# Kernel tuning notes

Measured on AMD Instinct MI355X. Metric: run time of the kernel, lower is better.

Reference implementation:

```python
"""Hybrid bidirectional encoder block (1 layer): parallel head groups (Hymba-style) of a
bidirectional Mamba-2 SSD mixer and a multi-scale PoolFormer-style pooling mixer. Both read the
same RMS-normalised input through ONE combined input projection and share ONE output projection.
This is followed by a gated conv-MLP channel mixer. Sandwich RMSNorm wraps every sub-layer, and a
Gemma-3n-style per-layer input embedding is added last.

Inputs:  x (BATCH, SEQ, D_MODEL) float32, p (DEPTH, BATCH, SEQ, 256) float32, plus per-layer
         parameters stacked along a leading DEPTH axis.
Output:  (BATCH, SEQ, D_MODEL)
"""
import jax, jax.numpy as jnp
from jax import lax
import numpy as np

D_MODEL = 2048
BATCH = 1
SEQ = 8192
DEPTH = 1

D_MIX = D_MODEL
D_SSD = D_MIX // 2
SSD_HEAD_DIM = 64
SSD_HEADS = D_SSD // SSD_HEAD_DIM
SSD_GROUPS = 2
SSD_HEADS_PER_GROUP = SSD_HEADS // SSD_GROUPS
SSD_STATE = 128
SSD_CONV = 5
SSD_CHUNK = 128
SSD_CONV_DIM = D_SSD + 2 * SSD_GROUPS * SSD_STATE
D_POOL = D_MIX - D_SSD
POOL_WINDOWS = (2, 4, 8, 16)
POOL_GROUPS = len(POOL_WINDOWS)
POOL_GROUP_DIM = D_POOL // POOL_GROUPS
D_IN_PROJ = D_SSD + SSD_CONV_DIM + 2 * SSD_HEADS + D_POOL
D_FF = 5632
FFN_CONV = 3
D_PLE = 256
EPS = 1e-6


F32 = jnp.float32


def rmsnorm(x, g):
    xf = x.astype(F32)
    y = xf * lax.rsqrt(jnp.mean(xf * xf, axis=-1, keepdims=True) + EPS)
    return (y * g.astype(F32)).astype(x.dtype)


def dwconv_centred(u, w, bias):
    """Depthwise centred conv over positions. u (b,L,C), w (K,C) with K odd, bias (C,)."""
    k = w.shape[0]
    L = u.shape[1]
    half = k // 2
    up = jnp.pad(u, ((0, 0), (half, half), (0, 0)))
    wf = w.astype(u.dtype)
    y = up[:, 0:L] * wf[0]
    for j in range(1, k):
        y = y + up[:, j:j + L] * wf[j]
    return y + bias.astype(u.dtype)


def ssd_scan(xs, dt, a, bm, cm):
    """Chunked Mamba-2 SSD scan (one direction, left-to-right).
    xs (b,L,g,e,p), dt (b,L,g,e) > 0, a (g,e) < 0, bm/cm (b,L,g,n). Returns (b,L,g,e,p) f32."""
    b, L, g, e, pdim = xs.shape
    n = bm.shape[-1]
    c = L // SSD_CHUNK
    q = SSD_CHUNK
    xdt = (xs.astype(F32) * dt[..., None]).reshape(b, c, q, g, e, pdim)
    da = jnp.moveaxis((dt * a).reshape(b, c, q, g, e), 2, -1)
    acum = jnp.cumsum(da, axis=-1)
    bmc = bm.astype(F32).reshape(b, c, q, g, n)
    cmc = cm.astype(F32).reshape(b, c, q, g, n)
    causal = jnp.tril(jnp.ones((q, q), dtype=bool))
    seg = acum[..., :, None] - acum[..., None, :]
    decay = jnp.exp(jnp.where(causal, seg, -jnp.inf))
    cb = jnp.einsum("bclgn,bcsgn->bcgls", cmc, bmc)
    y_diag = jnp.einsum("bcgls,bcgels,bcsgep->bclgep", cb, decay, xdt)
    decay_to_end = jnp.exp(acum[..., -1:] - acum)
    states = jnp.einsum("bclgn,bcgel,bclgep->bcgepn", bmc, decay_to_end, xdt)
    chunk_decay = jnp.exp(acum[..., -1])

    def step(h, inp):
        s, d = inp
        return h * d[..., None, None] + s, h

    h0 = jnp.zeros((b, g, e, pdim, n), F32)
    _, h_in = lax.scan(step, h0, (jnp.moveaxis(states, 1, 0), jnp.moveaxis(chunk_decay, 1, 0)))
    h_in = jnp.moveaxis(h_in, 0, 1)
    y_off = jnp.einsum("bclgn,bcgepn,bcgel->bclgep", cmc, h_in, jnp.exp(acum))
    return (y_diag + y_off).reshape(b, L, g, e, pdim)


def ssd_mixer(z, xbc, dt_raw, conv_w, conv_b, dt_bias, a_log, d_skip, norm_w):
    """Bidirectional Mamba-2 SSD head group. z (b,L,D_SSD), xbc (b,L,SSD_CONV_DIM), dt_raw (b,L,2H)."""
    b, L, _ = z.shape
    G, E = SSD_GROUPS, SSD_HEADS_PER_GROUP
    xbc = jax.nn.silu(dwconv_centred(xbc, conv_w, conv_b))
    xs, bm, cm = jnp.split(xbc, [D_SSD, D_SSD + G * SSD_STATE], axis=-1)
    xs = xs.reshape(b, L, G, E, SSD_HEAD_DIM)
    bm = bm.reshape(b, L, G, SSD_STATE)
    cm = cm.reshape(b, L, G, SSD_STATE)
    dt = jax.nn.softplus(dt_raw.astype(F32).reshape(b, L, 2, SSD_HEADS) + dt_bias.astype(F32))
    dt = dt.reshape(b, L, 2, G, E)
    a = (-jnp.exp(a_log.astype(F32))).reshape(2, G, E)
    flip = lambda t: jnp.flip(t, axis=1)
    y_fwd = ssd_scan(xs, dt[:, :, 0], a[0], bm, cm)
    y_bwd = flip(ssd_scan(flip(xs), flip(dt[:, :, 1]), a[1], flip(bm), flip(cm)))
    y = y_fwd + y_bwd + xs.astype(F32) * d_skip.astype(F32).reshape(G, E)[:, :, None]
    y = y.reshape(b, L, D_SSD) * jax.nn.silu(z.astype(F32))
    y = y.reshape(b, L, G, D_SSD // G)
    y = y * lax.rsqrt(jnp.mean(y * y, axis=-1, keepdims=True) + EPS)
    return (y.reshape(b, L, D_SSD) * norm_w.astype(F32)).astype(z.dtype)


def pool_mixer(u, w, scale):
    """Multi-scale centred mean pooling minus identity, per-group linear map, per-channel scale.
    u (b,L,D_POOL), w (POOL_GROUPS, cg, cg), scale (D_POOL,)."""
    b, L, _ = u.shape
    uf = u.astype(F32).reshape(b, L, POOL_GROUPS, POOL_GROUP_DIM)
    cs = jnp.concatenate([jnp.zeros((b, 1, POOL_GROUPS, POOL_GROUP_DIM), F32),
                          jnp.cumsum(uf, axis=1)], axis=1)
    t = jnp.arange(L)
    means = []
    for gi, k in enumerate(POOL_WINDOWS):
        lo = jnp.clip(t - k // 2, 0, L)
        hi = jnp.clip(t + (k - k // 2), 0, L)
        csg = cs[:, :, gi]
        cnt = (hi - lo).astype(F32)[None, :, None]
        means.append((csg[:, hi] - csg[:, lo]) / cnt)
    mixed = jnp.stack(means, axis=2) - uf
    y = jnp.einsum("blgc,gcd->blgd", mixed, w.astype(F32))
    return (y.reshape(b, L, D_POOL) * scale.astype(F32)).astype(u.dtype)


def conv_glu(hn, w_up, conv_w, conv_b, w_down):
    up = hn @ w_up
    gate, val = jnp.split(up, 2, axis=-1)
    gate = dwconv_centred(gate, conv_w, conv_b)
    return (jax.nn.gelu(gate, approximate=True) * val) @ w_down


def setup_inputs(seed: int = 0) -> dict:
    key = jax.random.key(seed)
    ks = jax.random.split(key, 24)
    nrm = lambda k, shape, s: jax.random.normal(k, shape, F32) * s
    gain = lambda k: 1.0 + 0.02 * jax.random.normal(k, (DEPTH, D_MODEL), F32)
    dt0 = jnp.exp(jax.random.uniform(ks[6], (DEPTH, 2, SSD_HEADS), F32,
                                     np.log(1e-3).astype(np.float32), np.log(1e-1).astype(np.float32)))
    dt_bias = dt0 + jnp.log(-jnp.expm1(-dt0))
    return {
        "x": jax.random.normal(ks[0], (BATCH, SEQ, D_MODEL), F32),
        "p": jax.random.normal(ks[1], (DEPTH, BATCH, SEQ, D_PLE), F32),
        "mix_norm_pre": gain(ks[2]),
        "mix_norm_post": gain(ks[3]),
        "w_in": nrm(ks[4], (DEPTH, D_MODEL, D_IN_PROJ), D_MODEL ** -0.5),
        "ssd_conv_w": nrm(ks[5], (DEPTH, SSD_CONV, SSD_CONV_DIM), SSD_CONV ** -0.5),
        "ssd_conv_b": nrm(ks[7], (DEPTH, SSD_CONV_DIM), 0.02),
        "ssd_dt_bias": dt_bias,
        "ssd_a_log": jnp.log(jax.random.uniform(ks[8], (DEPTH, 2, SSD_HEADS), F32, 1.0, 16.0)),
        "ssd_d": 1.0 + 0.1 * jax.random.normal(ks[9], (DEPTH, SSD_HEADS), F32),
        "ssd_norm": 1.0 + 0.02 * jax.random.normal(ks[10], (DEPTH, D_SSD), F32),
        "pool_w": nrm(ks[11], (DEPTH, POOL_GROUPS, POOL_GROUP_DIM, POOL_GROUP_DIM), POOL_GROUP_DIM ** -0.5),
        "pool_scale": 1.0 + 0.1 * jax.random.normal(ks[12], (DEPTH, D_POOL), F32),
        "w_out": nrm(ks[13], (DEPTH, D_MIX, D_MODEL), D_MIX ** -0.5),
        "ffn_norm_pre": gain(ks[14]),
        "ffn_norm_post": gain(ks[15]),
        "w_ffn_up": nrm(ks[16], (DEPTH, D_MODEL, 2 * D_FF), D_MODEL ** -0.5),
        "ffn_conv_w": nrm(ks[17], (DEPTH, FFN_CONV, D_FF), FFN_CONV ** -0.5),
        "ffn_conv_b": nrm(ks[18], (DEPTH, D_FF), 0.02),
        "w_ffn_down": nrm(ks[19], (DEPTH, D_FF, D_MODEL), D_FF ** -0.5),
        "ple_norm_pre": gain(ks[20]),
        "w_ple_gate": nrm(ks[21], (DEPTH, D_MODEL, D_MODEL), D_MODEL ** -0.5),
        "w_ple": nrm(ks[22], (DEPTH, D_PLE, D_MODEL), D_PLE ** -0.5),
        "ple_norm_post": gain(ks[23]),
    }


def reference(x, p, mix_norm_pre, mix_norm_post, w_in, ssd_conv_w, ssd_conv_b, ssd_dt_bias,
              ssd_a_log, ssd_d, ssd_norm, pool_w, pool_scale, w_out, ffn_norm_pre, ffn_norm_post,
              w_ffn_up, ffn_conv_w, ffn_conv_b, w_ffn_down, ple_norm_pre, w_ple_gate, w_ple,
              ple_norm_post):
    h = x
    split_at = [D_SSD, D_SSD + SSD_CONV_DIM, D_SSD + SSD_CONV_DIM + 2 * SSD_HEADS]
    for i in range(DEPTH):
        hn = rmsnorm(h, mix_norm_pre[i])
        proj = hn @ w_in[i]
        z, xbc, dt_raw, u = jnp.split(proj, split_at, axis=-1)
        y_ssd = ssd_mixer(z, xbc, dt_raw, ssd_conv_w[i], ssd_conv_b[i], ssd_dt_bias[i],
                          ssd_a_log[i], ssd_d[i], ssd_norm[i])
        y_pool = pool_mixer(u, pool_w[i], pool_scale[i])
        mix = jnp.concatenate([y_ssd, y_pool], axis=-1) @ w_out[i]
        h = h + rmsnorm(mix, mix_norm_post[i])
        hn = rmsnorm(h, ffn_norm_pre[i])
        ff = conv_glu(hn, w_ffn_up[i], ffn_conv_w[i], ffn_conv_b[i], w_ffn_down[i])
        h = h + rmsnorm(ff, ffn_norm_post[i])
        gate = jax.nn.sigmoid(rmsnorm(h, ple_norm_pre[i]) @ w_ple_gate[i])
        h = h + rmsnorm(gate * (p[i] @ w_ple[i]), ple_norm_post[i])
    return h
```

## Files before the change

kernel.hip:

```cpp
#include <hip/hip_runtime.h>
#include <hip/hip_cooperative_groups.h>
#include <cstdio>
#include <cstdint>
namespace cg = cooperative_groups;

namespace pg8 {
#define PG8_LAS __attribute__((address_space(3)))
typedef unsigned short bf16_t;
typedef short bf16x8 __attribute__((ext_vector_type(8)));
typedef float f32x4 __attribute__((ext_vector_type(4)));
typedef unsigned u32x4 __attribute__((ext_vector_type(4)));
typedef unsigned u32x2 __attribute__((ext_vector_type(2)));
constexpr int BM = 256, BK = 64, HALF = 128, HTB = HALF * BK * 2  , STAGE_BYTES = 8 * HTB, NXCD = 8, WGM = 8;

__host__ __device__ __forceinline__ int lds_byte(int r, int c) { const int st = (r >> 4) * 2 + (c >> 5), rr = r & 15, cc = c & 31, ob = rr * 64 + cc * 2; return st * 1024 + (ob ^ (((ob >> 9) & 1) << 5)); }
__host__ __device__ __forceinline__ void stage_rc(int b, int& R, int& C) { const int st = b / 1024, sb = b % 1024, swz = sb ^ (((sb >> 9) & 1) << 5); R = (st >> 1) * 16 + swz / 64; C = (st & 1) * 32 + (swz % 64) / 2; }
__host__ __device__ __forceinline__ int perm32(int rho) { const int n = rho >> 4, i = rho & 15; return 8 * (i >> 2) + 4 * n + (i & 3); }

struct Unit { int pm, pn; };
struct Gemm { const bf16_t* A; const bf16_t* Bt; int lda, ldb, K, a_pn_off;
    __device__ __forceinline__ const char* a_ptr(const Unit& u) const { return (const char*)(A + (size_t)u.pm * BM * lda + (size_t)u.pn * a_pn_off); }
    __device__ __forceinline__ const char* b_ptr(const Unit& u) const { return (const char*)(Bt + (size_t)u.pn * BM * ldb); }
};

// ... 397 lines not shown
        *(v2u*)(orow + (size_t)(lane + 64 * j) * 4) = (v2u){pk2(o.x, o.y), pk2(o.z, o.w)}; }
}
__device__ __forceinline__ void p0_prologue(const Ptrs& P, LAS unsigned char* lds, int G, int wave, int lane) {
    LAS float* scr = (LAS float*)(lds + wave * 16384);
    const int gw = blockIdx.x * NWAVES + wave, NGW = G * NWAVES;
    bf16* w_inT = (bf16*)(P.ws + WS_WIN); bf16* w_outT = (bf16*)(P.ws + WS_WOUT); bf16* w_upT = (bf16*)(P.ws + WS_WUP); bf16* w_downT = (bf16*)(P.ws + WS_WDOWN);
    bf16* w_gateT = (bf16*)(P.ws + WS_WGATE); bf16* w_pleT = (bf16*)(P.ws + WS_WPLE); bf16* w_poolT = (bf16*)(P.ws + WS_WPOOL);
    constexpr int I_IN = 32 * 113, I_OUT = 32 * 64, I_UP = 32 * 352, I_DOWN = 88 * 64, I_GATE = 32 * 64, I_PLE = 4 * 64, I_POOL = 4 * 32;
    constexpr int NITEMS = I_IN + I_OUT + I_UP + I_DOWN + I_GATE + I_PLE + I_POOL;
    for (int it = gw; it < NITEMS; it += NGW) {
        int r = it;
        if (r < I_IN) { const int kb = r / 113, nb = r % 113; const int drow = nb < 80 ? nb * 32 : (nb == 80 ? 3584 : (nb - 1) * 32);
            p0_transpose_item(P.w_in, 3616, w_inT, DM, drow, kb * 64, nb * 32, nullptr, scr, lane); continue; } r -= I_IN;
        if (r < I_OUT) { const int kb = r / 64, nb = r % 64; p0_transpose_item(P.w_out, DM, w_outT, DM, nb * 32, kb * 64, nb * 32, nullptr, scr, lane); continue; } r -= I_OUT;
        if (r < I_UP) { const int kb = r / 352, nb = r % 352; const int isv = nb >= 176, c0 = (nb - isv * 176) * 32; const int drow = (c0 >> 7) * 256 + isv * 128 + (c0 & 127);
            p0_transpose_item(P.w_ffn_up, 2 * DFF, w_upT, DM, drow, kb * 64, nb * 32, nullptr, scr, lane); continue; } r -= I_UP;
        if (r < I_DOWN) { const int kb = r / 64, nb = r % 64; p0_transpose_item(P.w_ffn_down, DM, w_downT, DFF, nb * 32, kb * 64, nb * 32, nullptr, scr, lane); continue; } r -= I_DOWN;
        if (r < I_GATE) { const int kb = r / 64, nb = r % 64; p0_transpose_item(P.w_ple_gate, DM, w_gateT, DM, nb * 32, kb * 64, nb * 32, nullptr, scr, lane); continue; } r -= I_GATE;
        if (r < I_PLE) { const int kb = r / 64, nb = r % 64; p0_transpose_item(P.w_ple, DM, w_pleT, DPLE, nb * 32, kb * 64, nb * 32, nullptr, scr, lane); continue; } r -= I_PLE;
        { const int gi = r / 32, q = r % 32, kb = q / 8, nb = q % 8;
          p0_transpose_item(P.pool_w + (size_t)gi * 65536, 256, w_poolT + (size_t)gi * 65536, 256, nb * 32, kb * 64, nb * 32, P.pool_scale + gi * 256, scr, lane); }
    }
    { v4u* zp = (v4u*)(w_inT + (size_t)3616 * DM); const int nz = 224 * DM * 2 / 16;
      for (int i = gw * 64 + lane; i < nz; i += NGW * 64) zp[i] = (v4u){0u, 0u, 0u, 0u}; }
    { const f32x4* ps = (const f32x4*)P.p; v2u* pd = (v2u*)(P.ws + WS_PBF); const int np = L * DPLE / 4;
      for (int i = gw * 64 + lane; i < np; i += NGW * 64) { const f32x4 v = ps[i]; pd[i] = (v2u){pk2(v.x, v.y), pk2(v.z, v.w)}; } }
    bf16* hn = (bf16*)(P.ws + WS_HN);
    for (int m = gw; m < L; m += NGW) rms_row_to_bf16(P.x + (size_t)m * DM, P.mix_norm_pre, hn + (size_t)m * DM, lane);
}

__device__ __forceinline__ float softplus_f(float x) { return fmaxf(x, 0.f) + log1pf(__expf(-fabsf(x))); }
template <int K> __device__ __forceinline__ void pool_item(const bf16* src, bf16* dst, int t0) {
    constexpr int H = K / 2, NR = 8 + K - 1;
    float v[NR];
#pragma unroll
    for (int r = 0; r < NR; ++r) { const int t = t0 - H + r; v[r] = (t >= 0 && t < L) ? bf2f(src[(size_t)t * NPROJ]) : 0.f; }
#pragma unroll
    for (int i = 0; i < 8; ++i) { const int t = t0 + i; const int lo = t - H > 0 ? t - H : 0, hi = t + H < L ? t + H : L; float s = 0.f;
#pragma unroll
        for (int r = 0; r < K; ++r) s += v[i + r];
        const float o = s / (float)(hi - lo) - v[i + H]; dst[(size_t)t * 1024] = (bf16)f2bf(o); }
}
__device__ __forceinline__ void p2_phase(const Ptrs& P, int G, int wave, int lane) {
    const int gw = blockIdx.x * NWAVES + wave, NGW = G * NWAVES;
    const bf16* proj = (const bf16*)(P.ws + WS_PROJ); const float* dtraw = (const float*)(P.ws + WS_DTRAW); float* tab = (float*)(P.ws + WS_TAB);
    bf16* xsT = (bf16*)(P.ws + WS_XST); bf16* Bm = (bf16*)(P.ws + WS_BM); bf16* BmT = (bf16*)(P.ws + WS_BMT); bf16* Cm = (bf16*)(P.ws + WS_CM); bf16* mixed = (bf16*)(P.ws + WS_MIXED);
    for (int id = gw; id < NCH * 2 * NH; id += NGW) {
        const int c = id >> 5, dir = (id >> 4) & 1, h = id & 15;
        const float bias = P.ssd_dt_bias[dir * NH + h], a = -__expf(P.ssd_a_log[dir * NH + h]);
        const int i0 = 2 * lane, i1 = 2 * lane + 1, l0 = dir ? 127 - i0 : i0, l1 = dir ? 127 - i1 : i1;
        const float dt0 = softplus_f(dtraw[(size_t)(c * 128 + l0) * 32 + dir * NH + h] + bias), dt1 = softplus_f(dtraw[(size_t)(c * 128 + l1) * 32 + dir * NH + h] + bias);
        const float da0 = dt0 * a, da1 = dt1 * a; float s = da0 + da1;
#pragma unroll
        for (int o = 1; o < 64; o <<= 1) { const float t = __shfl_up(s, o); if (lane >= o) s += t; }
        const float excl = s - (da0 + da1);
        float* ta = tab + ((size_t)(dir * NCH + c) * NH + h) * 128; float* td = tab + ((size_t)((2 + dir) * NCH + c) * NH + h) * 128;
        ta[l0] = excl + da0; ta[l1] = s; td[l0] = dt0; td[l1] = dt1;
    }
    for (int it = gw; it < 1024 * 24; it += NGW) {
        const int tb = it / 24, cb = it % 24, t0 = tb * 8, ch = cb * 64 + lane;
        const bf16* src = proj + 1024 + ch; float v[12];
#pragma unroll
        for (int r = 0; r < 12; ++r) { const int t = t0 - 2 + r; v[r] = (t >= 0 && t < L) ? bf2f(src[(size_t)t * NPROJ]) : 0.f; }
        float w[5];
#pragma unroll
        for (int j = 0; j < 5; ++j) w[j] = P.ssd_conv_w[j * 1536 + ch];
        const float b = P.ssd_conv_b[ch]; float o[8];
#pragma unroll
        for (int i = 0; i < 8; ++i) { float a = b;
#pragma unroll
            for (int j = 0; j < 5; ++j) a += w[j] * v[i + j];
            o[i] = a / (1.f + __expf(-a)); }
        const v4u pk = (v4u){pk2(o[0], o[1]), pk2(o[2], o[3]), pk2(o[4], o[5]), pk2(o[6], o[7])};
        const int c = t0 >> 7, l0 = t0 & 127;
        if (cb < 16) {
            *(v4u*)(xsT + ((size_t)((c * NH + cb) * 64 + lane)) * 128 + l0) = pk;
        } else if (cb < 20) {
            const int gn = ch - 1024, g = gn >> 7, n = gn & 127;
            *(v4u*)(BmT + ((size_t)((c * 2 + g) * 128 + n)) * 128 + l0) = pk;
#pragma unroll
            for (int i = 0; i < 8; ++i) Bm[(size_t)(t0 + i) * 256 + gn] = (bf16)f2bf(o[i]);
        } else {
            const int cn = ch - 1280;
#pragma unroll
            for (int i = 0; i < 8; ++i) Cm[(size_t)(t0 + i) * 256 + cn] = (bf16)f2bf(o[i]);
        }
    }
    for (int it = gw; it < 1024 * 16; it += NGW) {
        const int tb = it >> 4, cb = it & 15, t0 = tb * 8, ch = cb * 64 + lane, gi = cb >> 2;
        const bf16* src = proj + 2560 + ch; bf16* dst = mixed + ch;
        if (gi == 0) pool_item<2>(src, dst, t0); else if (gi == 1) pool_item<4>(src, dst, t0); else if (gi == 2) pool_item<8>(src, dst, t0); else pool_item<16>(src, dst, t0);
    }
}

__device__ __forceinline__ void p3_phase(const Ptrs& P, int G, int wave, int lane) {
    const int gw = blockIdx.x * NWAVES + wave, NGW = G * NWAVES, fr = lane & 15, fq = lane >> 4;
    const float* tab = (const float*)(P.ws + WS_TAB); const bf16* xsT = (const bf16*)(P.ws + WS_XST); const bf16* BmT = (const bf16*)(P.ws + WS_BMT); float* states = (float*)(P.ws + WS_STATES);
    for (int id = gw; id < NCH * 2 * NH; id += NGW) {
        const int c = id >> 5, dir = (id >> 4) & 1, h = id & 15, g = h >> 3;
        const float* ta = tab + ((size_t)(dir * NCH + c) * NH + h) * 128; const float* td = tab + ((size_t)((2 + dir) * NCH + c) * NH + h) * 128;
        const float a_end = dir ? ta[0] : ta[127];
        f32x4 acc[4][8];
#pragma unroll
        for (int mt = 0; mt < 4; ++mt)
#pragma unroll
            for (int nt = 0; nt < 8; ++nt) acc[mt][nt] = (f32x4){0.f, 0.f, 0.f, 0.f};
#pragma unroll 1
        for (int kk = 0; kk < 4; ++kk) {
            const int lb = kk * 32 + fq * 8;
            const f32x4 a0 = *(const f32x4*)(ta + lb), a1 = *(const f32x4*)(ta + lb + 4), d0 = *(const f32x4*)(td + lb), d1 = *(const f32x4*)(td + lb + 4);
            float w[8];
#pragma unroll
            for (int i = 0; i < 4; ++i) { w[i] = d0[i] * __expf(a_end - a0[i]); w[4 + i] = d1[i] * __expf(a_end - a1[i]); }
            bf16x8 Af[4];
#pragma unroll
            for (int mt = 0; mt < 4; ++mt) { const v4u raw = *(const v4u*)(xsT + ((size_t)((c * NH + h) * 64 + mt * 16 + fr)) * 128 + lb);
                v4u sc; sc.x = pk2(bflo(raw.x) * w[0], bfhi(raw.x) * w[1]); sc.y = pk2(bflo(raw.y) * w[2], bfhi(raw.y) * w[3]);
                sc.z = pk2(bflo(raw.z) * w[4], bfhi(raw.z) * w[5]); sc.w = pk2(bflo(raw.w) * w[6], bfhi(raw.w) * w[7]);
                Af[mt] = __builtin_bit_cast(bf16x8, sc); }
#pragma unroll
            for (int nt = 0; nt < 8; ++nt) { const bf16x8 Bf = *(const bf16x8*)(BmT + ((size_t)((c * 2 + g) * 128 + nt * 16 + fr)) * 128 + lb);
#pragma unroll
                for (int mt = 0; mt < 4; ++mt) acc[mt][nt] = __builtin_amdgcn_mfma_f32_16x16x32_bf16(Bf, Af[mt], acc[mt][nt], 0, 0, 0); }
        }
        float* so = states + ((size_t)((dir * NCH + c) * NH + h)) * 64 * 128;
#pragma unroll
        for (int mt = 0; mt < 4; ++mt)
#pragma unroll
            for (int nt = 0; nt < 8; ++nt) *(f32x4*)(so + (size_t)(mt * 16 + fr) * 128 + nt * 16 + fq * 4) = acc[mt][nt];
    }
}

__device__ __forceinline__ void p4_phase(const Ptrs& P, int G) {
    const float* tab = (const float*)(P.ws + WS_TAB); const float* states = (const float*)(P.ws + WS_STATES); bf16* hin = (bf16*)(P.ws + WS_HIN);
    for (int e = blockIdx.x * 512 + threadIdx.x; e < 2 * NH * 64 * 64; e += G * 512) {
        const int n2 = e & 63, p = (e >> 6) & 63, h = (e >> 12) & 15, dir = e >> 16;
        const size_t eo = (size_t)p * 128 + 2 * n2, cstride = (size_t)NH * 64 * 128;
        const float* sb = states + ((size_t)(dir * NCH) * NH + h) * 64 * 128 + eo; bf16* hb = hin + ((size_t)(dir * NCH) * NH + h) * 64 * 128 + eo;
        const float* ta = tab + ((size_t)(dir * NCH) * NH + h) * 128 + (dir ? 0 : 127);
        f32x2 st = (f32x2){0.f, 0.f};
#pragma unroll 1
        for (int i0 = 0; i0 < NCH; i0 += 8) {
            f32x2 sv[8]; float cd[8];
#pragma unroll
            for (int j = 0; j < 8; ++j) { const int c = dir ? NCH - 1 - (i0 + j) : i0 + j; sv[j] = *(const f32x2*)(sb + (size_t)c * cstride); cd[j] = ta[(size_t)c * NH * 128]; }
#pragma unroll
            for (int j = 0; j < 8; ++j) { const int c = dir ? NCH - 1 - (i0 + j) : i0 + j;
                *(unsigned*)(hb + (size_t)c * cstride) = pk2(st.x, st.y);
                const float d = __expf(cd[j]); st = st * d + sv[j]; }
        }
    }
}

__device__ __forceinline__ void p5_ssd_unit(const Ptrs& P, LAS unsigned char* lds, int c, int g, int tid, int wave, int lane) {
    const int fr = lane & 15, fq = lane >> 4;
    const float* tab = (const float*)(P.ws + WS_TAB); const bf16* xsT = (const bf16*)(P.ws + WS_XST); const bf16* Bm = (const bf16*)(P.ws + WS_BM); const bf16* Cm = (const bf16*)(P.ws + WS_CM);
    const bf16* hin = (const bf16*)(P.ws + WS_HIN); const bf16* proj = (const bf16*)(P.ws + WS_PROJ); bf16* ycat = (bf16*)(P.ws + WS_YCAT);
    LAS float* T = (LAS float*)lds;
    LAS v2u* ybuf = (LAS v2u*)(lds + 16384 + wave * 16384);
    __syncthreads();
    for (int idx = tid; idx < 4 * 8 * 128; idx += 512) { const int which = idx >> 10, hh = (idx >> 7) & 7, l = idx & 127; T[idx] = tab[((size_t)(which * NCH + c) * NH + g * 8 + hh) * 128 + l]; }
    __syncthreads();
    const int t0 = c * 128, lrow = wave * 16 + fr;
    bf16x8 Cf[4];
#pragma unroll
    for (int kk = 0; kk < 4; ++kk) Cf[kk] = *(const bf16x8*)(Cm + (size_t)(t0 + lrow) * 256 + g * 128 + kk * 32 + fq * 8);
    f32x4 cb[8];
#pragma unroll
    for (int st = 0; st < 8; ++st) { cb[st] = (f32x4){0.f, 0.f, 0.f, 0.f};
#pragma unroll
        for (int kk = 0; kk < 4; ++kk) { const bf16x8 Bf = *(const bf16x8*)(Bm + (size_t)(t0 + st * 16 + fr) * 256 + g * 128 + kk * 32 + fq * 8);
            cb[st] = __builtin_amdgcn_mfma_f32_16x16x32_bf16(Bf, Cf[kk], cb[st], 0, 0, 0); } }
    float sumsq = 0.f;
#pragma unroll 1
    for (int hh = 0; hh < 8; ++hh) {
        const int h = g * 8 + hh;
        const float alf = T[(0 * 8 + hh) * 128 + lrow], alb = T[(1 * 8 + hh) * 128 + lrow], dsk = P.ssd_d[h];
        bf16x8 Mf[4];
#pragma unroll
        for (int kk = 0; kk < 4; ++kk) { float mv[8];
#pragma unroll
            for (int hf = 0; hf < 2; ++hf) { const int st = 2 * kk + hf, s0 = st * 16 + fq * 4;
                const f32x4 asf = *(const LAS f32x4*)(T + (0 * 8 + hh) * 128 + s0), asb = *(const LAS f32x4*)(T + (1 * 8 + hh) * 128 + s0);
                const f32x4 dsf = *(const LAS f32x4*)(T + (2 * 8 + hh) * 128 + s0), dsb = *(const LAS f32x4*)(T + (3 * 8 + hh) * 128 + s0);
#pragma unroll
                for (int r = 0; r < 4; ++r) { const int s = s0 + r;
                    const float vf = (s <= lrow) ? __expf(fminf(alf - asf[r], 0.f)) * dsf[r] : 0.f;
                    const float vb = (s >= lrow) ? __expf(fminf(alb - asb[r], 0.f)) * dsb[r] : 0.f;
                    mv[hf * 4 + r] = cb[st][r] * (vf + vb) + ((s == lrow) ? dsk : 0.f); } }
            const v4u pk = (v4u){pk2(mv[0], mv[1]), pk2(mv[2], mv[3]), pk2(mv[4], mv[5]), pk2(mv[6], mv[7])};
            Mf[kk] = __builtin_bit_cast(bf16x8, pk); }
        f32x4 accY[4], accF[4], accB[4];
#pragma unroll
        for (int pt = 0; pt < 4; ++pt) { accY[pt] = (f32x4){0.f, 0.f, 0.f, 0.f}; accF[pt] = accY[pt]; accB[pt] = accY[pt]; }
        const bf16* xh = xsT + ((size_t)(c * NH + h) * 64) * 128;
        const bf16* hf_ = hin + ((size_t)((0 * NCH + c) * NH + h) * 64) * 128; const bf16* hb_ = hin + ((size_t)((1 * NCH + c) * NH + h) * 64) * 128;
#pragma unroll
        for (int kk = 0; kk < 4; ++kk)
#pragma unroll
            for (int pt = 0; pt < 4; ++pt) { const bf16* xr = xh + (size_t)(pt * 16 + fr) * 128;
                const v2u lo = *(const v2u*)(xr + (2 * kk) * 16 + fq * 4), hi = *(const v2u*)(xr + (2 * kk + 1) * 16 + fq * 4);
                const bf16x8 Xf = __builtin_bit_cast(bf16x8, ((v4u){lo.x, lo.y, hi.x, hi.y}));
                accY[pt] = __builtin_amdgcn_mfma_f32_16x16x32_bf16(Xf, Mf[kk], accY[pt], 0, 0, 0);
                const bf16x8 Hf = *(const bf16x8*)(hf_ + (size_t)(pt * 16 + fr) * 128 + kk * 32 + fq * 8);
                accF[pt] = __builtin_amdgcn_mfma_f32_16x16x32_bf16(Hf, Cf[kk], accF[pt], 0, 0, 0);
                const bf16x8 Hb = *(const bf16x8*)(hb_ + (size_t)(pt * 16 + fr) * 128 + kk * 32 + fq * 8);
                accB[pt] = __builtin_amdgcn_mfma_f32_16x16x32_bf16(Hb, Cf[kk], accB[pt], 0, 0, 0); }
        const float ef = __expf(alf), eb = __expf(alb);
#pragma unroll
        for (int pt = 0; pt < 4; ++pt) {
            const v2u zr = *(const v2u*)(proj + (size_t)(t0 + lrow) * NPROJ + h * 64 + pt * 16 + fq * 4);
            const float z[4] = {bflo(zr.x), bfhi(zr.x), bflo(zr.y), bfhi(zr.y)}; float y[4];
#pragma unroll
            for (int r = 0; r < 4; ++r) { y[r] = (accY[pt][r] + ef * accF[pt][r] + eb * accB[pt][r]) * (z[r] / (1.f + __expf(-z[r]))); sumsq += y[r] * y[r]; }
            ybuf[(hh * 4 + pt) * 64 + lane] = (v2u){pk2(y[0], y[1]), pk2(y[2], y[3])}; }
    }
    sumsq += __shfl_xor(sumsq, 16); sumsq += __shfl_xor(sumsq, 32);
    const float rs = 1.f / sqrtf(sumsq * (1.f / 512.f) + EPS);
    LDS_WAIT();
#pragma unroll
    for (int hh = 0; hh < 8; ++hh)
#pragma unroll
        for (int pt = 0; pt < 4; ++pt) { const v2u yv = ybuf[(hh * 4 + pt) * 64 + lane]; const int ch = g * 512 + hh * 64 + pt * 16 + fq * 4; const f32x4 nw = *(const f32x4*)(P.ssd_norm + ch);
            *(v2u*)(ycat + (size_t)(t0 + lrow) * DM + ch) = (v2u){pk2(bflo(yv.x) * rs * nw.x, bfhi(yv.x) * rs * nw.y), pk2(bflo(yv.y) * rs * nw.z, bfhi(yv.y) * rs * nw.w)}; }
}

__device__ __forceinline__ void res_norm_norm_row(const float* m, const float* hin, float* hout, const float* g1, const float* g2, bf16* hn, int lane) {
    f32x4 v[8]; float s = 0.f;
#pragma unroll
    for (int j = 0; j < 8; ++j) { v[j] = ((const f32x4*)m)[lane + 64 * j]; s += dot4(v[j]); }
    const float r1 = 1.f / sqrtf(wave_sum(s) * (1.f / DM) + EPS); float s2 = 0.f;
#pragma unroll
    for (int j = 0; j < 8; ++j) { const f32x4 gv = ((const f32x4*)g1)[lane + 64 * j], hv = ((const f32x4*)hin)[lane + 64 * j]; v[j] = hv + v[j] * r1 * gv; s2 += dot4(v[j]); ((f32x4*)hout)[lane + 64 * j] = v[j]; }
    const float r2 = 1.f / sqrtf(wave_sum(s2) * (1.f / DM) + EPS);
#pragma unroll
    for (int j = 0; j < 8; ++j) { const f32x4 gv = ((const f32x4*)g2)[lane + 64 * j]; const f32x4 o = v[j] * r2 * gv; *(v2u*)(hn + (size_t)(lane + 64 * j) * 4) = (v2u){pk2(o.x, o.y), pk2(o.z, o.w)}; }
}
__device__ __forceinline__ void res_norm_row(const float* m, const float* hin, float* hout, const float* g1, int lane) {
    f32x4 v[8]; float s = 0.f;
#pragma unroll
    for (int j = 0; j < 8; ++j) { v[j] = ((const f32x4*)m)[lane + 64 * j]; s += dot4(v[j]); }
    const float r1 = 1.f / sqrtf(wave_sum(s) * (1.f / DM) + EPS);
#pragma unroll
    for (int j = 0; j < 8; ++j) { const f32x4 gv = ((const f32x4*)g1)[lane + 64 * j], hv = ((const f32x4*)hin)[lane + 64 * j]; ((f32x4*)hout)[lane + 64 * j] = hv + v[j] * r1 * gv; }
}

__device__ __forceinline__ float gelu_tanh(float x) { const float u = 0.7978845608028654f * (x + 0.044715f * x * x * x); const float t = 1.f - 2.f / (1.f + __expf(2.f * u)); return 0.5f * x * (1.f + t); }
__device__ __forceinline__ void p9_phase(const Ptrs& P, int G, int wave, int lane) {
    const int gw = blockIdx.x * NWAVES + wave, NGW = G * NWAVES;
    bf16* up = (bf16*)(P.ws + WS_UP);
    for (int it = gw; it < 1024 * 11; it += NGW) {
        const int tb = it / 11, cb = it % 11, t0 = tb * 8, ch = cb * 512 + lane * 8;
        float w0[8], w1[8], w2[8], bb[8];
#pragma unroll
        for (int q = 0; q < 2; ++q) { const f32x4 a = *(const f32x4*)(P.ffn_conv_w + ch + 4 * q), b = *(const f32x4*)(P.ffn_conv_w + DFF + ch + 4 * q), c = *(const f32x4*)(P.ffn_conv_w + 2 * DFF + ch + 4 * q), d = *(const f32x4*)(P.ffn_conv_b + ch + 4 * q);
#pragma unroll
            for (int e = 0; e < 4; ++e) { w0[4 * q + e] = a[e]; w1[4 * q + e] = b[e]; w2[4 * q + e] = c[e]; bb[4 * q + e] = d[e]; } }
        v4u prev, cur, nxt;
        prev = (t0 > 0) ? *(const v4u*)(up + (size_t)(t0 - 1) * (2 * DFF) + ch) : (v4u){0u, 0u, 0u, 0u};
        cur = *(const v4u*)(up + (size_t)t0 * (2 * DFF) + ch);
#pragma unroll
        for (int i = 0; i < 8; ++i) { const int t = t0 + i;
            nxt = (t + 1 < L) ? *(const v4u*)(up + (size_t)(t + 1) * (2 * DFF) + ch) : (v4u){0u, 0u, 0u, 0u};
            const v4u vv = *(const v4u*)(up + (size_t)t * (2 * DFF) + DFF + ch);
            const unsigned pw[4] = {prev.x, prev.y, prev.z, prev.w}, cw[4] = {cur.x, cur.y, cur.z, cur.w}, nw[4] = {nxt.x, nxt.y, nxt.z, nxt.w}, vw[4] = {vv.x, vv.y, vv.z, vv.w}; unsigned ow[4];
#pragma unroll
            for (int q = 0; q < 4; ++q) {
                const float g0 = bb[2 * q] + w0[2 * q] * bflo(pw[q]) + w1[2 * q] * bflo(cw[q]) + w2[2 * q] * bflo(nw[q]);
                const float g1 = bb[2 * q + 1] + w0[2 * q + 1] * bfhi(pw[q]) + w1[2 * q + 1] * bfhi(cw[q]) + w2[2 * q + 1] * bfhi(nw[q]);
                ow[q] = pk2(gelu_tanh(g0) * bflo(vw[q]), gelu_tanh(g1) * bfhi(vw[q])); }
            *(v4u*)(up + (size_t)t * (2 * DFF) + DFF + ch) = (v4u){ow[0], ow[1], ow[2], ow[3]};
            prev = cur; cur = nxt; }
    }
}

struct Args { Ptrs P; int ph_lo, ph_hi, coop, pad; };
__global__ void __launch_bounds__(NWAVES * 64, 2) fwd_kernel(Args args) {
    extern __shared__ __attribute__((aligned(16))) unsigned char lds_raw[];
    LAS unsigned char* lds = (LAS unsigned char*)lds_raw;
    const Ptrs& P = args.P;
    const int G = gridDim.x;
#define PH_VARS int tid_ = threadIdx.x; asm volatile("" : "+v"(tid_)); const int tid = tid_, lane = tid & 63, wave = __builtin_amdgcn_readfirstlane(tid >> 6), gw = blockIdx.x * NWAVES + wave, NGW = G * NWAVES; (void)tid; (void)lane; (void)gw; (void)NGW;
    const int lo = args.ph_lo, hi = args.ph_hi;
#define IN(k) (lo <= (k) && (k) < hi)
    volatile LAS unsigned* MISC = (volatile LAS unsigned*)(lds + LDS_MISC);
    if (threadIdx.x < 32) MISC[threadIdx.x] = 0u;
    __syncthreads();
    XcdBarrier bar; bar.bar = (unsigned*)P.ws + CW_BAR; bar.x = 0; bar.st = nullptr;
    if (args.coop) bar = xcd_barrier_post((unsigned*)P.ws + CW_BAR, MISC + 8);
    if (args.coop == 2) cg::this_grid().sync();
#define SEAM(k) do { if (IN(k) && IN((k) + 1)) { xcd_barrier(bar); } } while (0)
    unsigned char* ws = P.ws;
#define HN ((bf16*)(ws + WS_HN))

    if (IN(0)) { PH_VARS p0_prologue(P, lds, G, wave, lane); } SEAM(0);
    if (IN(1)) {
        pg8::Gemm g{HN, (const bf16*)(ws + WS_WIN), DM, DM, DM, 0}; pg8::StaticOrder S; S.init(L, NPROJ_PAD, G, (int)blockIdx.x);
        pg8::EpiProj E{(bf16*)(ws + WS_PROJ), (float*)(ws + WS_DTRAW)};
        pg8::gemm_phase<pg8::EpiProj, pg8::StaticOrder, true, true>(lds, g, S, E);
    } SEAM(1);
    if (IN(2)) { PH_VARS p2_phase(P, G, wave, lane); } SEAM(2);
    if (IN(3)) { PH_VARS p3_phase(P, G, wave, lane); } SEAM(3);
    if (IN(4)) { p4_phase(P, G); } SEAM(4);
    if (IN(5)) { PH_VARS
        for (int u = blockIdx.x; u < NCH * 2; u += G) p5_ssd_unit(P, lds, u >> 1, u & 1, tid, wave, lane);
        __syncthreads();
        int k256 = 256; asm volatile("" : "+s"(k256));
        {
            pg8::Gemm g{(const bf16*)(ws + WS_MIXED), (const bf16*)(ws + WS_WPOOL), 1024, 256, k256, 256}; pg8::StaticOrder S; S.init(L, 1024, G, (int)((blockIdx.x + G / 2) % G));
            pg8::EpiBf16 E{(bf16*)(ws + WS_YCAT) + 1024, DM};
            pg8::gemm_phase<pg8::EpiBf16, pg8::StaticOrder, true, true>(lds, g, S, E);
        }
        {
            pg8::Gemm g{(const bf16*)(ws + WS_PBF), (const bf16*)(ws + WS_WPLE), DPLE, DPLE, k256, 0}; pg8::StaticOrder S; S.init(L, DM, G, (int)blockIdx.x);
            pg8::EpiBf16 E{(bf16*)(ws + WS_PP), DM};
            pg8::gemm_phase<pg8::EpiBf16, pg8::StaticOrder, true, true>(lds, g, S, E);
        }
    } SEAM(5);
    if (IN(6)) {
        pg8::Gemm g{(const bf16*)(ws + WS_YCAT), (const bf16*)(ws + WS_WOUT), DM, DM, DM, 0}; pg8::StaticOrder S; S.init(L, DM, G, (int)blockIdx.x);
        pg8::EpiF32 E{(float*)(ws + WS_MIX), DM};
        pg8::gemm_phase<pg8::EpiF32, pg8::StaticOrder, true, true>(lds, g, S, E);
    } SEAM(6);
    if (IN(7)) { PH_VARS
        for (int m = gw; m < L; m += NGW) res_norm_norm_row((const float*)(ws + WS_MIX) + (size_t)m * DM, P.x + (size_t)m * DM, P.out + (size_t)m * DM, P.mix_norm_post, P.ffn_norm_pre, HN + (size_t)m * DM, lane);
    } SEAM(7);
    if (IN(8)) {
        pg8::Gemm g{HN, (const bf16*)(ws + WS_WUP), DM, DM, DM, 0}; pg8::StaticOrder S; S.init(L, 2 * DFF, G, (int)blockIdx.x);
        pg8::EpiGlu E{(bf16*)(ws + WS_ACT), (float*)(ws + WS_EDGE), P.ffn_conv_w, P.ffn_conv_b, lds + LDS_XCH};
        pg8::gemm_phase<pg8::EpiGlu, pg8::StaticOrder, true, true>(lds, g, S, E);
    } SEAM(8);
    if (IN(10)) { PH_VARS
        pg8::Gemm g{(const bf16*)(ws + WS_ACT), (const bf16*)(ws + WS_WDOWN), DFF, DFF, DFF, 0}; pg8::StaticOrder S; S.init(L, DM, G, (int)blockIdx.x);
        { pg8::Unit u0; if (S.next(0, u0)) { const int pm = u0.pm; const float* E = (const float*)(ws + WS_EDGE); bf16* act = (bf16*)(ws + WS_ACT); const float* Ec = E + (size_t)pm * 6 * DFF;
            for (int idx = tid; idx < 2 * DFF; idx += NWAVES * 64) { const int which = idx >= DFF, ch = idx - which * DFF; float prev, cur, next, val; int row;
                if (!which) { prev = pm > 0 ? E[((size_t)(pm - 1) * 6 + 3) * DFF + ch] : 0.f; cur = Ec[0 * DFF + ch]; next = Ec[1 * DFF + ch]; val = Ec[4 * DFF + ch]; row = 256 * pm; }
                else { prev = Ec[2 * DFF + ch]; cur = Ec[3 * DFF + ch]; next = pm < 31 ? E[((size_t)(pm + 1) * 6 + 0) * DFF + ch] : 0.f; val = Ec[5 * DFF + ch]; row = 256 * pm + 255; }
                const float a = P.ffn_conv_b[ch] + P.ffn_conv_w[ch] * prev + P.ffn_conv_w[DFF + ch] * cur + P.ffn_conv_w[2 * DFF + ch] * next;
                act[(size_t)row * DFF + ch] = (bf16)f2bf(pg8::gelu_tanh_f(a) * val); } }
          __builtin_amdgcn_fence(__ATOMIC_SEQ_CST, "agent"); __syncthreads(); }
        pg8::EpiF32 E{(float*)(ws + WS_FF), DM};
        pg8::gemm_phase<pg8::EpiF32, pg8::StaticOrder, true, true>(lds, g, S, E);
    } SEAM(10);
    if (IN(11)) { PH_VARS
        bf16* hn3 = (bf16*)(ws + WS_HN3);
        for (int m = gw; m < L; m += NGW) res_norm_norm_row((const float*)(ws + WS_FF) + (size_t)m * DM, P.out + (size_t)m * DM, P.out + (size_t)m * DM, P.ffn_norm_post, P.ple_norm_pre, hn3 + (size_t)m * DM, lane);
    } SEAM(11);
    if (IN(12)) {
        pg8::Gemm g{(const bf16*)(ws + WS_HN3), (const bf16*)(ws + WS_WGATE), DM, DM, DM, 0}; pg8::StaticOrder S; S.init(L, DM, G, (int)blockIdx.x);
        pg8::EpiGate E{(float*)(ws + WS_T), (const bf16*)(ws + WS_PP), DM};
        pg8::gemm_phase<pg8::EpiGate, pg8::StaticOrder, true, true>(lds, g, S, E);
    } SEAM(12);
    if (IN(13)) { PH_VARS
        for (int m = gw; m < L; m += NGW) res_norm_row((const float*)(ws + WS_T) + (size_t)m * DM, P.out + (size_t)m * DM, P.out + (size_t)m * DM, P.ple_norm_post, lane);
    }
#undef IN
#undef SEAM
}

extern "C" void kernel_launch(void* const* d_in, const int* in_sizes, int n_in, void* d_out, int out_size, void* d_ws, size_t ws_size, hipStream_t stream) {
    static int grid = 0;
    if (grid == 0) {
        if (n_in != 24 || in_sizes[0] != L * DM || out_size != L * DM || ws_size < WS_END) { fprintf(stderr, "kernel_launch: unexpected shapes / workspace (n_in %d, ws %zu, need %zu)\n", n_in, ws_size, (size_t)WS_END); grid = -1; return; }
        int dev = 0, cus = 0, per_cu = 0;
        hipGetDevice(&dev); hipDeviceGetAttribute(&cus, hipDeviceAttributeMultiprocessorCount, dev);
        if (hipFuncSetAttribute((const void*)fwd_kernel, hipFuncAttributeMaxDynamicSharedMemorySize, LDS_BYTES) != hipSuccess) { fprintf(stderr, "kernel_launch: hipFuncSetAttribute failed\n"); grid = -1; return; }
        if (hipOccupancyMaxActiveBlocksPerMultiprocessor(&per_cu, (const void*)fwd_kernel, NWAVES * 64, LDS_BYTES) != hipSuccess || per_cu < 1) { fprintf(stderr, "kernel_launch: occupancy query says %d\n", per_cu); per_cu = 1; }
        (void)hipGetLastError();
        grid = cus * 1;
    }
    if (grid < 0) return;
    Args a{};
    const float** pp = (const float**)&a.P;
    for (int i = 0; i < 24; ++i) pp[i] = (const float*)d_in[i];
    a.P.out = (float*)d_out; a.P.ws = (unsigned char*)d_ws;
#if MK_N_LAUNCHES == 1
    if (hipMemsetAsync(d_ws, 0, CTL_ZERO_BYTES, stream) != hipSuccess) { fprintf(stderr, "kernel_launch: memset of the barrier words failed\n"); return; }
    a.ph_lo = 0; a.ph_hi = N_PHASES; a.coop = 1;
    void* kargs[] = {&a};
    hipError_t e = hipLaunchCooperativeKernel((const void*)fwd_kernel, dim3(grid), dim3(NWAVES * 64), kargs, LDS_BYTES, stream);
    if (e != hipSuccess) fprintf(stderr, "cooperative launch failed: %s (grid %d)\n", hipGetErrorString(e), grid);
#else
    for (int li = 0; li < N_PHASES; ++li) { a.ph_lo = li; a.ph_hi = li + 1; a.coop = 0;
        for (int rep = 0; rep < 1 + (int)((DUP_MASK >> li) & 1u); ++rep) hipLaunchKernelGGL(fwd_kernel, dim3(grid), dim3(NWAVES * 64), LDS_BYTES, stream, a); }
#endif
}
```

Before: 1.364 ms.

## Split SSD chunk units by row half and stage X/state tiles in LDS

Each SSD unit now covers half of the chunk rows (64 rows) with waves split across two head subsets, which doubles the number of units. The xs and incoming-state tiles for each head are loaded cooperatively into padded LDS and shared by the waves instead of being read from global memory by every wave. The decay-mask construction skips the masked half of each block and only does both directions on the diagonal block. The y output is written to global memory, then re-read and normalised after a cross-wave LDS reduction of the squares. This adds barriers and a second global pass over y, and the pool GEMM start offset is also changed.

```diff
diff --git a/kernel.hip b/kernel.hip
--- a/kernel.hip
+++ b/kernel.hip
@@ -573,16 +573,23 @@
     }
 }
 
-__device__ __forceinline__ void p5_ssd_unit(const Ptrs& P, LAS unsigned char* lds, int c, int g, int tid, int wave, int lane) {
-    const int fr = lane & 15, fq = lane >> 4;
+constexpr int P5_PITCH = 272, P5_MAT = 64 * P5_PITCH, P5_STAGE = 16384, P5_Q = P5_STAGE + 6 * P5_MAT;
+__device__ __forceinline__ void p5_ssd_unit(const Ptrs& P, LAS unsigned char* lds, int c, int g, int rh, int tid, int wave, int lane) {
+    const int fr = lane & 15, fq = lane >> 4, rt = wave & 3, hs = wave >> 2, grt = rh * 4 + rt;
     const float* tab = (const float*)(P.ws + WS_TAB); const bf16* xsT = (const bf16*)(P.ws + WS_XST); const bf16* Bm = (const bf16*)(P.ws + WS_BM); const bf16* Cm = (const bf16*)(P.ws + WS_CM);
     const bf16* hin = (const bf16*)(P.ws + WS_HIN); const bf16* proj = (const bf16*)(P.ws + WS_PROJ); bf16* ycat = (bf16*)(P.ws + WS_YCAT);
     LAS float* T = (LAS float*)lds;
-    LAS v2u* ybuf = (LAS v2u*)(lds + 16384 + wave * 16384);
+    LAS unsigned char* SB = lds + P5_STAGE;
+    LAS float* Q = (LAS float*)(lds + P5_Q);
+    const int t0 = c * 128, lrow = 64 * rh + 16 * rt + fr;
+    const int srow0 = tid >> 4, scol = tid & 15;
+    v4u R[12];
+#define P5_LOAD(i) do { _Pragma("unroll") for (int k = 0; k < 12; ++k) { const int mi = k >> 1, hsel = mi / 3, mat = mi % 3, row = srow0 + 32 * (k & 1), h = g * 8 + hsel * 4 + (i); \
+        const bf16* src = (mat == 0) ? xsT + ((size_t)(c * NH + h) * 64 + row) * 128 : hin + ((size_t)(((mat - 1) * NCH + c) * NH + h) * 64 + row) * 128; \
+        R[k] = *(const v4u*)(src + scol * 8); } } while (0)
+#define P5_STORE() do { _Pragma("unroll") for (int k = 0; k < 12; ++k) { const int mi = k >> 1, row = srow0 + 32 * (k & 1); *(LAS v4u*)(SB + mi * P5_MAT + row * P5_PITCH + scol * 16) = R[k]; } } while (0)
     __syncthreads();
     for (int idx = tid; idx < 4 * 8 * 128; idx += 512) { const int which = idx >> 10, hh = (idx >> 7) & 7, l = idx & 127; T[idx] = tab[((size_t)(which * NCH + c) * NH + g * 8 + hh) * 128 + l]; }
-    __syncthreads();
-    const int t0 = c * 128, lrow = wave * 16 + fr;
     bf16x8 Cf[4];
 #pragma unroll
     for (int kk = 0; kk < 4; ++kk) Cf[kk] = *(const bf16x8*)(Cm + (size_t)(t0 + lrow) * 256 + g * 128 + kk * 32 + fq * 8);
@@ -593,39 +600,51 @@
         for (int kk = 0; kk < 4; ++kk) { const bf16x8 Bf = *(const bf16x8*)(Bm + (size_t)(t0 + st * 16 + fr) * 256 + g * 128 + kk * 32 + fq * 8);
             cb[st] = __builtin_amdgcn_mfma_f32_16x16x32_bf16(Bf, Cf[kk], cb[st], 0, 0, 0); } }
     float sumsq = 0.f;
+    bf16* yrow = ycat + (size_t)(t0 + lrow) * DM + g * 512 + hs * 256 + fq * 4;
 #pragma unroll 1
-    for (int hh = 0; hh < 8; ++hh) {
-        const int h = g * 8 + hh;
+    for (int i = 0; i < 4; ++i) {
+        P5_LOAD(i);
+        P5_STORE();
+        __syncthreads();
+        const int hh = hs * 4 + i, h = g * 8 + hh;
         const float alf = T[(0 * 8 + hh) * 128 + lrow], alb = T[(1 * 8 + hh) * 128 + lrow], dsk = P.ssd_d[h];
         bf16x8 Mf[4];
 #pragma unroll
         for (int kk = 0; kk < 4; ++kk) { float mv[8];
 #pragma unroll
             for (int hf = 0; hf < 2; ++hf) { const int st = 2 * kk + hf, s0 = st * 16 + fq * 4;
-                const f32x4 asf = *(const LAS f32x4*)(T + (0 * 8 + hh) * 128 + s0), asb = *(const LAS f32x4*)(T + (1 * 8 + hh) * 128 + s0);
-                const f32x4 dsf = *(const LAS f32x4*)(T + (2 * 8 + hh) * 128 + s0), dsb = *(const LAS f32x4*)(T + (3 * 8 + hh) * 128 + s0);
-#pragma unroll
-                for (int r = 0; r < 4; ++r) { const int s = s0 + r;
-                    const float vf = (s <= lrow) ? __expf(fminf(alf - asf[r], 0.f)) * dsf[r] : 0.f;
-                    const float vb = (s >= lrow) ? __expf(fminf(alb - asb[r], 0.f)) * dsb[r] : 0.f;
-                    mv[hf * 4 + r] = cb[st][r] * (vf + vb) + ((s == lrow) ? dsk : 0.f); } }
+                if (st < grt) {
+                    const f32x4 asf = *(const LAS f32x4*)(T + (0 * 8 + hh) * 128 + s0), dsf = *(const LAS f32x4*)(T + (2 * 8 + hh) * 128 + s0);
+#pragma unroll
+                    for (int r = 0; r < 4; ++r) mv[hf * 4 + r] = cb[st][r] * (__expf(fminf(alf - asf[r], 0.f)) * dsf[r]);
+                } else if (st > grt) {
+                    const f32x4 asb = *(const LAS f32x4*)(T + (1 * 8 + hh) * 128 + s0), dsb = *(const LAS f32x4*)(T + (3 * 8 + hh) * 128 + s0);
+#pragma unroll
+                    for (int r = 0; r < 4; ++r) mv[hf * 4 + r] = cb[st][r] * (__expf(fminf(alb - asb[r], 0.f)) * dsb[r]);
+                } else {
+                    const f32x4 asf = *(const LAS f32x4*)(T + (0 * 8 + hh) * 128 + s0), asb = *(const LAS f32x4*)(T + (1 * 8 + hh) * 128 + s0);
+                    const f32x4 dsf = *(const LAS f32x4*)(T + (2 * 8 + hh) * 128 + s0), dsb = *(const LAS f32x4*)(T + (3 * 8 + hh) * 128 + s0);
+#pragma unroll
+                    for (int r = 0; r < 4; ++r) { const int s = s0 + r;
+                        const float vf = (s <= lrow) ? __expf(fminf(alf - asf[r], 0.f)) * dsf[r] : 0.f;
+                        const float vb = (s >= lrow) ? __expf(fminf(alb - asb[r], 0.f)) * dsb[r] : 0.f;
+                        mv[hf * 4 + r] = cb[st][r] * (vf + vb) + ((s == lrow) ? dsk : 0.f); } } }
             const v4u pk = (v4u){pk2(mv[0], mv[1]), pk2(mv[2], mv[3]), pk2(mv[4], mv[5]), pk2(mv[6], mv[7])};
             Mf[kk] = __builtin_bit_cast(bf16x8, pk); }
         f32x4 accY[4], accF[4], accB[4];
 #pragma unroll
         for (int pt = 0; pt < 4; ++pt) { accY[pt] = (f32x4){0.f, 0.f, 0.f, 0.f}; accF[pt] = accY[pt]; accB[pt] = accY[pt]; }
-        const bf16* xh = xsT + ((size_t)(c * NH + h) * 64) * 128;
-        const bf16* hf_ = hin + ((size_t)((0 * NCH + c) * NH + h) * 64) * 128; const bf16* hb_ = hin + ((size_t)((1 * NCH + c) * NH + h) * 64) * 128;
+        const LAS unsigned char* Sx = SB + (hs * 3 + 0) * P5_MAT; const LAS unsigned char* Sf = SB + (hs * 3 + 1) * P5_MAT; const LAS unsigned char* Sb = SB + (hs * 3 + 2) * P5_MAT;
 #pragma unroll
         for (int kk = 0; kk < 4; ++kk)
 #pragma unroll
-            for (int pt = 0; pt < 4; ++pt) { const bf16* xr = xh + (size_t)(pt * 16 + fr) * 128;
-                const v2u lo = *(const v2u*)(xr + (2 * kk) * 16 + fq * 4), hi = *(const v2u*)(xr + (2 * kk + 1) * 16 + fq * 4);
+            for (int pt = 0; pt < 4; ++pt) { const int ro = (pt * 16 + fr) * P5_PITCH;
+                const v2u lo = *(const LAS v2u*)(Sx + ro + ((2 * kk) * 16 + fq * 4) * 2), hi = *(const LAS v2u*)(Sx + ro + ((2 * kk + 1) * 16 + fq * 4) * 2);
                 const bf16x8 Xf = __builtin_bit_cast(bf16x8, ((v4u){lo.x, lo.y, hi.x, hi.y}));
                 accY[pt] = __builtin_amdgcn_mfma_f32_16x16x32_bf16(Xf, Mf[kk], accY[pt], 0, 0, 0);
-                const bf16x8 Hf = *(const bf16x8*)(hf_ + (size_t)(pt * 16 + fr) * 128 + kk * 32 + fq * 8);
+                const bf16x8 Hf = *(const LAS bf16x8*)(Sf + ro + (kk * 32 + fq * 8) * 2);
                 accF[pt] = __builtin_amdgcn_mfma_f32_16x16x32_bf16(Hf, Cf[kk], accF[pt], 0, 0, 0);
-                const bf16x8 Hb = *(const bf16x8*)(hb_ + (size_t)(pt * 16 + fr) * 128 + kk * 32 + fq * 8);
+                const bf16x8 Hb = *(const LAS bf16x8*)(Sb + ro + (kk * 32 + fq * 8) * 2);
                 accB[pt] = __builtin_amdgcn_mfma_f32_16x16x32_bf16(Hb, Cf[kk], accB[pt], 0, 0, 0); }
         const float ef = __expf(alf), eb = __expf(alb);
 #pragma unroll
@@ -634,16 +653,20 @@
             const float z[4] = {bflo(zr.x), bfhi(zr.x), bflo(zr.y), bfhi(zr.y)}; float y[4];
 #pragma unroll
             for (int r = 0; r < 4; ++r) { y[r] = (accY[pt][r] + ef * accF[pt][r] + eb * accB[pt][r]) * (z[r] / (1.f + __expf(-z[r]))); sumsq += y[r] * y[r]; }
-            ybuf[(hh * 4 + pt) * 64 + lane] = (v2u){pk2(y[0], y[1]), pk2(y[2], y[3])}; }
+            *(v2u*)(yrow + i * 64 + pt * 16) = (v2u){pk2(y[0], y[1]), pk2(y[2], y[3])}; }
+        __syncthreads();
     }
     sumsq += __shfl_xor(sumsq, 16); sumsq += __shfl_xor(sumsq, 32);
-    const float rs = 1.f / sqrtf(sumsq * (1.f / 512.f) + EPS);
-    LDS_WAIT();
-#pragma unroll
-    for (int hh = 0; hh < 8; ++hh)
-#pragma unroll
-        for (int pt = 0; pt < 4; ++pt) { const v2u yv = ybuf[(hh * 4 + pt) * 64 + lane]; const int ch = g * 512 + hh * 64 + pt * 16 + fq * 4; const f32x4 nw = *(const f32x4*)(P.ssd_norm + ch);
-            *(v2u*)(ycat + (size_t)(t0 + lrow) * DM + ch) = (v2u){pk2(bflo(yv.x) * rs * nw.x, bfhi(yv.x) * rs * nw.y), pk2(bflo(yv.y) * rs * nw.z, bfhi(yv.y) * rs * nw.w)}; }
+    if (fq == 0) Q[hs * 64 + rt * 16 + fr] = sumsq;
+    __syncthreads();
+    const float rs = 1.f / sqrtf((Q[rt * 16 + fr] + Q[64 + rt * 16 + fr]) * (1.f / 512.f) + EPS);
+#pragma unroll
+    for (int i = 0; i < 4; ++i)
+#pragma unroll
+        for (int pt = 0; pt < 4; ++pt) { bf16* yp = yrow + i * 64 + pt * 16; const v2u yv = *(const v2u*)yp; const int ch = g * 512 + (hs * 4 + i) * 64 + pt * 16 + fq * 4; const f32x4 nw = *(const f32x4*)(P.ssd_norm + ch);
+            *(v2u*)yp = (v2u){pk2(bflo(yv.x) * rs * nw.x, bfhi(yv.x) * rs * nw.y), pk2(bflo(yv.y) * rs * nw.z, bfhi(yv.y) * rs * nw.w)}; }
+#undef P5_LOAD
+#undef P5_STORE
 }
 
 __device__ __forceinline__ void res_norm_norm_row(const float* m, const float* hin, float* hout, const float* g1, const float* g2, bf16* hn, int lane) {
@@ -724,11 +747,11 @@
     if (IN(3)) { PH_VARS p3_phase(P, G, wave, lane); } SEAM(3);
     if (IN(4)) { p4_phase(P, G); } SEAM(4);
     if (IN(5)) { PH_VARS
-        for (int u = blockIdx.x; u < NCH * 2; u += G) p5_ssd_unit(P, lds, u >> 1, u & 1, tid, wave, lane);
+        for (int u = blockIdx.x; u < NCH * 4; u += G) p5_ssd_unit(P, lds, u >> 2, (u >> 1) & 1, u & 1, tid, wave, lane);
         __syncthreads();
         int k256 = 256; asm volatile("" : "+s"(k256));
         {
-            pg8::Gemm g{(const bf16*)(ws + WS_MIXED), (const bf16*)(ws + WS_WPOOL), 1024, 256, k256, 256}; pg8::StaticOrder S; S.init(L, 1024, G, (int)((blockIdx.x + G / 2) % G));
+            pg8::Gemm g{(const bf16*)(ws + WS_MIXED), (const bf16*)(ws + WS_WPOOL), 1024, 256, k256, 256}; pg8::StaticOrder S; S.init(L, 1024, G, (int)blockIdx.x);
             pg8::EpiBf16 E{(bf16*)(ws + WS_YCAT) + 1024, DM};
             pg8::gemm_phase<pg8::EpiBf16, pg8::StaticOrder, true, true>(lds, g, S, E);
         }
```

Measured after the change: 1.280 ms. -6.2%, faster.
